# Kernel optimization log

Hardware: AMD Instinct MI355X
Metric: run time of the kernel (lower is better)

## Reference

```python
"""Hybrid decoder layer with parallel head groups (Hymba-style integration).

One trunk layer, then a final RMSNorm:
  h = x + W_out [ ConvGroup(z) || gMLPGroup(z) ],  z = RMSNorm(x) @ W_in + b_in
  h = h + CrossAttn(RMSNorm(h), RMSNorm(mem))      (4 heads, 256 memory tokens)
  h = h + SwiGLU(RMSNorm(h))
  y = RMSNorm(h)
ConvGroup : Conformer conv module: GLU -> causal depthwise conv (width 31)
            -> LayerNorm over channels -> swish (its final pointwise projection
            is the conv block of the shared output projection W_out).
gMLPGroup : GELU channel projection split into u, v; LayerNorm(v); per-head
            causal (lower-triangular) 128x128 position mixing inside chunks of
            128 positions; output u * (W_s v + b).
Inputs : x (BATCH, SEQ, D_MODEL) float32, mem (BATCH, MEM_LEN, D_MODEL) float32,
         plus all learned parameters.
Output : (BATCH, SEQ, D_MODEL).
"""
import jax, jax.numpy as jnp
from jax import lax

D_MODEL = 1024
BATCH = 4
SEQ = 4096
DEPTH = 1

MIX_WIDTH = D_MODEL
CONV_WIDTH = MIX_WIDTH // 2
CONV_KERNEL = 31
GM_WIDTH = MIX_WIDTH - CONV_WIDTH
GM_HEADS = 8
GM_HEAD_DIM = GM_WIDTH // GM_HEADS
CHUNK = 128
IN_COLS = 2 * CONV_WIDTH + 2 * GM_WIDTH
MEM_LEN = 256
XA_HEADS = 4
XA_HEAD_DIM = D_MODEL // XA_HEADS
FFN_HIDDEN = ((8 * D_MODEL // 3 + 255) // 256) * 256
RMS_EPS = 1e-6
LN_EPS = 1e-5


def rmsnorm(x, g):
    xf = x.astype(jnp.float32)
    y = xf * lax.rsqrt(jnp.mean(xf * xf, axis=-1, keepdims=True) + RMS_EPS)
    return (y * g.astype(jnp.float32)).astype(x.dtype)


def layernorm(x, g, b):
    xf = x.astype(jnp.float32)
    mu = jnp.mean(xf, axis=-1, keepdims=True)
    var = jnp.mean(jnp.square(xf - mu), axis=-1, keepdims=True)
    y = (xf - mu) * lax.rsqrt(var + LN_EPS)
    return (y * g.astype(jnp.float32) + b.astype(jnp.float32)).astype(x.dtype)


def causal_depthwise_conv(a, w, b):
    k, c = w.shape
    a_pad = jnp.pad(a, ((0, 0), (k - 1, 0), (0, 0)))
    y = lax.conv_general_dilated(
        a_pad, w[:, None, :], window_strides=(1,), padding='VALID',
        dimension_numbers=('NWC', 'WIO', 'NWC'), feature_group_count=c)
    return y + b


def conformer_conv_group(za, zg, conv_w, conv_b, ln_g, ln_b):
    a = za * jax.nn.sigmoid(zg)
    a = causal_depthwise_conv(a, conv_w, conv_b)
    a = layernorm(a, ln_g, ln_b)
    return jax.nn.silu(a)


def gmlp_group(zu, zv, ln_g, ln_b, w_s, b_s):
    u = jax.nn.gelu(zu)
    v = layernorm(jax.nn.gelu(zv), ln_g, ln_b)
    bsz, s, _ = v.shape
    vh = v.reshape(bsz, s // CHUNK, CHUNK, GM_HEADS, GM_HEAD_DIM)
    mask = jnp.tril(jnp.ones((CHUNK, CHUNK), dtype=bool))
    ws = jnp.where(mask[None], w_s, jnp.zeros_like(w_s))
    mixed = jnp.einsum('hts,bnshd->bnthd', ws, vh)
    mixed = mixed + b_s.T[None, None, :, :, None]
    return u * mixed.reshape(bsz, s, GM_WIDTH)


def cross_attention(hn, mn, wq, wkv, wo):
    bsz, s, _ = hn.shape
    q = (hn @ wq).reshape(bsz, s, XA_HEADS, XA_HEAD_DIM)
    kv = mn @ wkv
    k, v = jnp.split(kv, 2, axis=-1)
    k = k.reshape(bsz, MEM_LEN, XA_HEADS, XA_HEAD_DIM)
    v = v.reshape(bsz, MEM_LEN, XA_HEADS, XA_HEAD_DIM)
    scale = XA_HEAD_DIM ** -0.5
    scores = jnp.einsum('bshd,bmhd->bhsm', q, k).astype(jnp.float32) * scale
    p = jax.nn.softmax(scores, axis=-1).astype(v.dtype)
    o = jnp.einsum('bhsm,bmhd->bshd', p, v).reshape(bsz, s, D_MODEL)
    return o @ wo


def swiglu(hn, w_gate_up, w_down):
    gu = hn @ w_gate_up
    g, u = jnp.split(gu, 2, axis=-1)
    return (jax.nn.silu(g) * u) @ w_down


def setup_inputs(seed: int = 0) -> dict:
    key = jax.random.key(seed)
    ks = jax.random.split(key, 24)
    f32 = jnp.float32

    def nrm(k, shape, scale):
        return jax.random.normal(k, shape, f32) * scale

    def gain(k, n):
        return jnp.ones((n,), f32) + 0.05 * jax.random.normal(k, (n,), f32)

    return {
        "x": nrm(ks[0], (BATCH, SEQ, D_MODEL), 1.0),
        "mem": nrm(ks[1], (BATCH, MEM_LEN, D_MODEL), 1.0),
        "norm_mix_g": gain(ks[2], D_MODEL),
        "w_in": nrm(ks[3], (D_MODEL, IN_COLS), D_MODEL ** -0.5),
        "b_in": nrm(ks[4], (IN_COLS,), 0.02),
        "conv_w": nrm(ks[5], (CONV_KERNEL, CONV_WIDTH), CONV_KERNEL ** -0.5),
        "conv_b": nrm(ks[6], (CONV_WIDTH,), 0.02),
        "conv_ln_g": gain(ks[7], CONV_WIDTH),
        "conv_ln_b": nrm(ks[8], (CONV_WIDTH,), 0.02),
        "gm_ln_g": gain(ks[9], GM_WIDTH),
        "gm_ln_b": nrm(ks[10], (GM_WIDTH,), 0.02),
        "gm_w_s": nrm(ks[11], (GM_HEADS, CHUNK, CHUNK), CHUNK ** -0.5),
        "gm_b_s": jnp.ones((GM_HEADS, CHUNK), f32) + 0.1 * jax.random.normal(ks[12], (GM_HEADS, CHUNK), f32),
        "w_out": nrm(ks[13], (MIX_WIDTH, D_MODEL), MIX_WIDTH ** -0.5),
        "norm_xa_g": gain(ks[14], D_MODEL),
        "mem_norm_g": gain(ks[15], D_MODEL),
        "xa_wq": nrm(ks[16], (D_MODEL, D_MODEL), D_MODEL ** -0.5),
        "xa_wkv": nrm(ks[17], (D_MODEL, 2 * D_MODEL), D_MODEL ** -0.5),
        "xa_wo": nrm(ks[18], (D_MODEL, D_MODEL), D_MODEL ** -0.5),
        "norm_ffn_g": gain(ks[19], D_MODEL),
        "ffn_w_gate_up": nrm(ks[20], (D_MODEL, 2 * FFN_HIDDEN), D_MODEL ** -0.5),
        "ffn_w_down": nrm(ks[21], (FFN_HIDDEN, D_MODEL), FFN_HIDDEN ** -0.5),
        "final_norm_g": gain(ks[22], D_MODEL),
    }


def reference(x, mem, norm_mix_g, w_in, b_in, conv_w, conv_b, conv_ln_g, conv_ln_b,
              gm_ln_g, gm_ln_b, gm_w_s, gm_b_s, w_out, norm_xa_g, mem_norm_g,
              xa_wq, xa_wkv, xa_wo, norm_ffn_g, ffn_w_gate_up, ffn_w_down,
              final_norm_g):
    h = x
    mn = rmsnorm(mem, mem_norm_g)
    for _ in range(DEPTH):
        hn = rmsnorm(h, norm_mix_g)
        z = hn @ w_in + b_in
        za, zg, zu, zv = jnp.split(
            z, [CONV_WIDTH, 2 * CONV_WIDTH, 2 * CONV_WIDTH + GM_WIDTH], axis=-1)
        conv_out = conformer_conv_group(za, zg, conv_w, conv_b, conv_ln_g, conv_ln_b)
        gm_out = gmlp_group(zu, zv, gm_ln_g, gm_ln_b, gm_w_s, gm_b_s)
        h = h + jnp.concatenate([conv_out, gm_out], axis=-1) @ w_out
        h = h + cross_attention(rmsnorm(h, norm_xa_g), mn, xa_wq, xa_wkv, xa_wo)
        h = h + swiglu(rmsnorm(h, norm_ffn_g), ffn_w_gate_up, ffn_w_down)
    return rmsnorm(h, final_norm_g)
```

## Files before the change

kernel.hip:

```cpp
#include <hip/hip_runtime.h>
#include <hip/hip_cooperative_groups.h>
#include <cstdio>
#include <cstdint>
namespace cg = cooperative_groups;

#define LAS __attribute__((address_space(3)))
typedef unsigned short bf16_t;
typedef short bf16x8 __attribute__((ext_vector_type(8)));
typedef float f32x4 __attribute__((ext_vector_type(4)));
typedef float f32x2 __attribute__((ext_vector_type(2)));
typedef unsigned u32x4 __attribute__((ext_vector_type(4)));
typedef unsigned u32x2 __attribute__((ext_vector_type(2)));

constexpr int D = 1024, NB = 4, SEQ = 4096, M = NB * SEQ, CW = 512, GW = 512, CHUNK = 128, MEML = 256, MR = NB * MEML, FF = 2816;
constexpr float RMS_EPS = 1e-6f, LN_EPS = 1e-5f;
constexpr float LOG2E = 1.4426950408889634f;
constexpr float QSCALE = 0.0625f * LOG2E;

constexpr size_t MiB = 1u << 20;
constexpr size_t WS_BT1 = 0 * MiB;
constexpr size_t WS_WOUT = 4 * MiB;
constexpr size_t WS_WQ = 6 * MiB;
constexpr size_t WS_WKV = 8 * MiB;
constexpr size_t WS_WO = 12 * MiB;
constexpr size_t WS_WGU = 14 * MiB;
constexpr size_t WS_WD = 25 * MiB;
constexpr size_t WS_WSB = 31 * MiB;
constexpr size_t WS_MN = 32 * MiB;
constexpr size_t WS_KM = 34 * MiB;
constexpr size_t WS_VT = 36 * MiB;
constexpr size_t WS_SSQ1 = 38 * MiB, WS_SSQ2 = 39 * MiB, WS_SSQ3 = 40 * MiB;
constexpr size_t WS_HB = 48 * MiB;
constexpr size_t WS_HN = 80 * MiB;
constexpr size_t WS_AGLU = 112 * MiB;
constexpr size_t WS_U = 128 * MiB;
constexpr size_t WS_GVT = 144 * MiB;
constexpr size_t WS_Q = 112 * MiB;
constexpr size_t WS_ACT = 80 * MiB;
constexpr int LDS_BYTES = 147456;


constexpr size_t WS_CTL = 41 * MiB;
constexpr size_t CTL_ZERO_BYTES = 32768;
#define XB_TMO      128
#define XB_XCNT(j)  (256  + 64 * (j))
#define XB_XSUB(j)  (1280 + 64 * (j))
#define XB_XGEN(j)  (2304 + 64 * (j))
#define XB_TOP      3328
#define XB_TOPGEN   3392
#define XB_SPIN_CAP (1u << 18)
__device__ __forceinline__ unsigned xb_ld(unsigned* p)              { return __hip_atomic_load(p, __ATOMIC_RELAXED, __HIP_MEMORY_SCOPE_AGENT); }
__device__ __forceinline__ unsigned xb_add(unsigned* p, unsigned v) { return __hip_atomic_fetch_add(p, v, __ATOMIC_RELAXED, __HIP_MEMORY_SCOPE_AGENT); }
__device__ __forceinline__ unsigned xb_xcc_id() { return (unsigned)__builtin_amdgcn_s_getreg((3 << 11) | 20) & 0xFu; }
#define XB_SPIN(cond, bar) do { unsigned _sp = 0; while (cond) { __builtin_amdgcn_s_sleep(1); \
    if ((++_sp & 255u) == 0u) { if (xb_ld(&(bar)[XB_TMO])) break; if (_sp > XB_SPIN_CAP) { atomicAdd(&(bar)[XB_TMO], 1u); break; } } } } while (0)
struct XcdBarrier { unsigned* bar; unsigned x; volatile LAS unsigned* st; };
__device__ __forceinline__ XcdBarrier xcd_barrier_post(unsigned* bar, volatile LAS unsigned* st) {
    XcdBarrier b; b.bar = bar; b.x = xb_xcc_id(); b.st = st;
    if (threadIdx.x == 0) (void)xb_add(&bar[XB_XCNT(b.x)], 1u);
    return b;
}
__device__ __forceinline__ void xcd_barrier_complete(unsigned* bar, unsigned x, unsigned& nloc, unsigned& nx) {
    const unsigned G = gridDim.x * gridDim.y * gridDim.z;
    unsigned sum, cnt, mine, sp = 0u;
    for (;;) {
        sum = 0u; cnt = 0u; mine = 0u;
// ... 144 lines not shown
        }
        if (wr == 0) PG8_BAR;
        E(acc, cur, wr, wc, fr, fq);
        if (!has_next) break;
#pragma unroll
        for (int a = 0; a < 2; ++a)
#pragma unroll
            for (int b = 0; b < 2; ++b)
#pragma unroll
                for (int m = 0; m < 4; ++m)
#pragma unroll
                    for (int n = 0; n < 2; ++n) acc[a][b][m][n] = (f32x4){0.f, 0.f, 0.f, 0.f};
        cur = nxt; cA = nA; cB = nB; ++ui;
        if (wr == 1) PG8_BAR;
    }
    PG8_WAIT_V(0);
    PG8_BAR;
#undef PG8_SA
#undef PG8_SB
#undef PG8_STAGE
#undef PG8_LDA
#undef PG8_LDB
#undef PG8_MMA
#undef PG8_WAIT_V
#undef PG8_WAIT_L
#undef PG8_BAR
#undef PG8_SCHED
}
}
using pg8::Unit;

#define EPI_ROW(ai, m) (un.pm * 256 + (ai) * 128 + wr * 64 + (m) * 16 + fr)
struct EpiP1 {
    bf16_t* aglu; bf16_t* u; bf16_t* gvT; const float* b_in;
    __device__ __forceinline__ void operator()(const f32x4 (&acc)[2][2][4][2], const Unit& un, int wr, int wc, int fr, int fq) const {
        if (un.kind == 0) {
            const int c0 = un.pn * 128 + wc * 32 + 8 * fq;
            f32x4 ba[2], bg[2];
#pragma unroll
            for (int n = 0; n < 2; ++n) { ba[n] = *(const f32x4*)(b_in + c0 + 4 * n); bg[n] = *(const f32x4*)(b_in + 512 + c0 + 4 * n); }
#pragma unroll
            for (int ai = 0; ai < 2; ++ai)
#pragma unroll
                for (int m = 0; m < 4; ++m) {
                    f32x4 v[2];
#pragma unroll
                    for (int n = 0; n < 2; ++n) { const f32x4 za = acc[ai][0][m][n] + ba[n], zg = acc[ai][1][m][n] + bg[n];
#pragma unroll
                        for (int j = 0; j < 4; j += 2) { const f32x2 sg = sigmoid2_(zg[j], zg[j + 1]); v[n][j] = za[j] * sg[0]; v[n][j + 1] = za[j + 1] * sg[1]; } }
                    *(u32x4*)(aglu + (size_t)EPI_ROW(ai, m) * CW + c0) = pack8(v[0], v[1]);
                }
        } else if (un.kind == 1) {
#pragma unroll
            for (int bj = 0; bj < 2; ++bj) {
                const int cu = un.pn * 256 + bj * 128 + wc * 32 + 8 * fq;
                f32x4 bb[2];
#pragma unroll
                for (int n = 0; n < 2; ++n) bb[n] = *(const f32x4*)(b_in + 1024 + cu + 4 * n);
#pragma unroll
                for (int ai = 0; ai < 2; ++ai)
#pragma unroll
                    for (int m = 0; m < 4; ++m) {
                        f32x4 v[2];
#pragma unroll
                        for (int n = 0; n < 2; ++n) { const f32x4 z = acc[ai][bj][m][n] + bb[n];
#pragma unroll
                            for (int j = 0; j < 4; j += 2) { const f32x2 ge = gelu2_(z[j], z[j + 1]); v[n][j] = ge[0]; v[n][j + 1] = ge[1]; } }
                        *(u32x4*)(u + (size_t)EPI_ROW(ai, m) * GW + cu) = pack8(v[0], v[1]);
                    }
            }
        } else {
#pragma unroll
            for (int ai = 0; ai < 2; ++ai)
#pragma unroll
                for (int m = 0; m < 4; ++m) {
                    const int ch = EPI_ROW(ai, m);
                    const float bb = b_in[1536 + ch];
#pragma unroll
                    for (int bj = 0; bj < 2; ++bj) {
                        const int tok = un.pn * 256 + bj * 128 + wc * 32 + 8 * fq;
                        f32x4 v[2];
#pragma unroll
                        for (int n = 0; n < 2; ++n)
#pragma unroll
                            for (int j = 0; j < 4; j += 2) { const f32x2 ge = gelu2_(acc[ai][bj][m][n][j] + bb, acc[ai][bj][m][n][j + 1] + bb); v[n][j] = ge[0]; v[n][j + 1] = ge[1]; }
                        *(u32x4*)(gvT + (size_t)ch * M + tok) = pack8(v[0], v[1]);
                    }
                }
        }
    }
};
struct EpiKV {
    bf16_t* o0; bf16_t* o1;
    __device__ __forceinline__ void operator()(const f32x4 (&acc)[2][2][4][2], const Unit& un, int wr, int wc, int fr, int fq) const {
        bf16_t* o = un.kind == 0 ? o0 : o1;
#pragma unroll
        for (int ai = 0; ai < 2; ++ai)
#pragma unroll
            for (int m = 0; m < 4; ++m)
#pragma unroll
                for (int bj = 0; bj < 2; ++bj)
                    *(u32x4*)(o + (size_t)EPI_ROW(ai, m) * 1024 + un.pn * 256 + bj * 128 + wc * 32 + 8 * fq) = pack8(acc[ai][bj][m][0], acc[ai][bj][m][1]);
    }
};
template <bool RES_BF16> struct EpiRes {
    const float* resf; bf16_t* hb; float* ssq;
    __device__ __forceinline__ void operator()(const f32x4 (&acc)[2][2][4][2], const Unit& un, int wr, int wc, int fr, int fq) const {
        const size_t off0 = (size_t)(un.pm * 256 + wr * 64 + fr) * D + un.pn * 256 + wc * 32 + 8 * fq;
        if (RES_BF16) {
            u32x4 hv[2][4][2];
#pragma unroll
            for (int ai = 0; ai < 2; ++ai)
#pragma unroll
                for (int m = 0; m < 4; ++m)
#pragma unroll
                    for (int bj = 0; bj < 2; ++bj) hv[ai][m][bj] = *(const u32x4*)(hb + off0 + (size_t)(ai * 128 + m * 16) * D + bj * 128);
#pragma unroll
            for (int ai = 0; ai < 2; ++ai)
#pragma unroll
                for (int m = 0; m < 4; ++m) {
                    float ss = 0.f;
#pragma unroll
                    for (int bj = 0; bj < 2; ++bj) {
                        const u32x4 h4 = hv[ai][m][bj];
                        const f32x4 v0 = acc[ai][bj][m][0] + (f32x4){bf_lo(h4.x), bf_hi(h4.x), bf_lo(h4.y), bf_hi(h4.y)}, v1 = acc[ai][bj][m][1] + (f32x4){bf_lo(h4.z), bf_hi(h4.z), bf_lo(h4.w), bf_hi(h4.w)};
                        *(u32x4*)(hb + off0 + (size_t)(ai * 128 + m * 16) * D + bj * 128) = pack8(v0, v1);
                        ss += (v0[0] * v0[0] + v0[1] * v0[1]) + (v0[2] * v0[2] + v0[3] * v0[3]) + (v1[0] * v1[0] + v1[1] * v1[1]) + (v1[2] * v1[2] + v1[3] * v1[3]);
                    }
                    ss += __shfl_xor(ss, 16); ss += __shfl_xor(ss, 32);
                    if (fq == 0) ssq[(size_t)EPI_ROW(ai, m) * 16 + un.pn * 4 + wc] = ss;
                }
        } else {
#pragma unroll
            for (int aim = 0; aim < 4; ++aim) {
                const int ai = aim >> 1;
                f32x4 rv[4][2][2];
#pragma unroll
                for (int m = 2 * (aim & 1); m < 2 * (aim & 1) + 2; ++m)
#pragma unroll
                    for (int bj = 0; bj < 2; ++bj) { const float* p = resf + off0 + (size_t)(ai * 128 + m * 16) * D + bj * 128; rv[m][bj][0] = *(const f32x4*)p; rv[m][bj][1] = *(const f32x4*)(p + 4); }
#pragma unroll
                for (int m = 2 * (aim & 1); m < 2 * (aim & 1) + 2; ++m) {
                    float ss = 0.f;
#pragma unroll
                    for (int bj = 0; bj < 2; ++bj) {
                        const f32x4 v0 = acc[ai][bj][m][0] + rv[m][bj][0], v1 = acc[ai][bj][m][1] + rv[m][bj][1];
                        *(u32x4*)(hb + off0 + (size_t)(ai * 128 + m * 16) * D + bj * 128) = pack8(v0, v1);
                        ss += (v0[0] * v0[0] + v0[1] * v0[1]) + (v0[2] * v0[2] + v0[3] * v0[3]) + (v1[0] * v1[0] + v1[1] * v1[1]) + (v1[2] * v1[2] + v1[3] * v1[3]);
                    }
                    ss += __shfl_xor(ss, 16); ss += __shfl_xor(ss, 32);
                    if (fq == 0) ssq[(size_t)EPI_ROW(ai, m) * 16 + un.pn * 4 + wc] = ss;
                }
                asm volatile("" ::: "memory");
            }
        }
    }
};
struct EpiFinal {
    const bf16_t* hb; float* out; float* ssqp; unsigned* cnt; const float* g;
    __device__ __forceinline__ void operator()(f32x4 (&acc)[2][2][4][2], const Unit& un, int wr, int wc, int fr, int fq) const {
        const size_t off0 = (size_t)(un.pm * 256 + wr * 64 + fr) * D + un.pn * 256 + wc * 32 + 8 * fq;
        {
            u32x4 hv[2][4][2];
#pragma unroll
            for (int ai = 0; ai < 2; ++ai)
#pragma unroll
                for (int m = 0; m < 4; ++m)
#pragma unroll
                    for (int bj = 0; bj < 2; ++bj) hv[ai][m][bj] = *(const u32x4*)(hb + off0 + (size_t)(ai * 128 + m * 16) * D + bj * 128);
#pragma unroll
            for (int ai = 0; ai < 2; ++ai)
#pragma unroll
                for (int m = 0; m < 4; ++m) {
// ... 127 lines not shown
    const f32x4* xr = (const f32x4*)xrow + lane; const f32x4* gr = (const f32x4*)g + lane;
    f32x4 v[8]; float s0 = 0.f, s1 = 0.f;
#pragma unroll
    for (int j = 0; j < 8; ++j) v[j] = xr[64 * j];
#pragma unroll
    for (int j = 0; j < 4; ++j) { s0 += (v[j][0] * v[j][0] + v[j][1] * v[j][1]) + (v[j][2] * v[j][2] + v[j][3] * v[j][3]); s1 += (v[4 + j][0] * v[4 + j][0] + v[4 + j][1] * v[4 + j][1]) + (v[4 + j][2] * v[4 + j][2] + v[4 + j][3] * v[4 + j][3]); }
    const float r0 = 1.0f / sqrtf(wave_sum(s0) * (1.0f / D) + RMS_EPS), r1 = 1.0f / sqrtf(wave_sum(s1) * (1.0f / D) + RMS_EPS);
    u32x2* o8 = (u32x2*)orow + lane;
#pragma unroll
    for (int j = 0; j < 4; ++j) { const f32x4 gg = gr[64 * j]; u32x2 w;
        w.x = cvt_pk_bf16(v[j][0] * r0 * gg[0], v[j][1] * r0 * gg[1]); w.y = cvt_pk_bf16(v[j][2] * r0 * gg[2], v[j][3] * r0 * gg[3]); o8[64 * j] = w;
        w.x = cvt_pk_bf16(v[4 + j][0] * r1 * gg[0], v[4 + j][1] * r1 * gg[1]); w.y = cvt_pk_bf16(v[4 + j][2] * r1 * gg[2], v[4 + j][3] * r1 * gg[3]); o8[256 + 64 * j] = w; }
}
__device__ __forceinline__ void rms_row4_to_bf16(const float* xrow, const float* g, bf16_t* orow, int lane) {
    const f32x4* xr = (const f32x4*)xrow + lane; const f32x4* gr = (const f32x4*)g + lane;
    f32x4 v[16]; float ss[4];
#pragma unroll
    for (int j = 0; j < 16; ++j) v[j] = xr[64 * j];
#pragma unroll
    for (int r = 0; r < 4; ++r) { float s = 0.f;
#pragma unroll
        for (int j = 0; j < 4; ++j) s += (v[4 * r + j][0] * v[4 * r + j][0] + v[4 * r + j][1] * v[4 * r + j][1]) + (v[4 * r + j][2] * v[4 * r + j][2] + v[4 * r + j][3] * v[4 * r + j][3]);
        ss[r] = s; }
#pragma unroll
    for (int o = 1; o < 64; o <<= 1) {
#pragma unroll
        for (int r = 0; r < 4; ++r) ss[r] += __shfl_xor(ss[r], o); }
    u32x2* o8 = (u32x2*)orow + lane;
#pragma unroll
    for (int j = 0; j < 4; ++j) { const f32x4 gg = gr[64 * j];
#pragma unroll
        for (int r = 0; r < 4; ++r) { const float rr = 1.0f / sqrtf(ss[r] * (1.0f / D) + RMS_EPS); const f32x4 x = v[4 * r + j]; u32x2 w;
            w.x = cvt_pk_bf16(x[0] * rr * gg[0], x[1] * rr * gg[1]); w.y = cvt_pk_bf16(x[2] * rr * gg[2], x[3] * rr * gg[3]); o8[256 * r + 64 * j] = w; } }
}
__device__ __forceinline__ void p0_prologue(const Args& a, LAS unsigned char* lds, int bid, int G, int wid, int lane) {
    LAS float* scr = (LAS float*)(lds + wid * 16384);
    const int gw = bid * 8 + wid, NGW = G * 8;
    unsigned char* ws = a.ws;
    constexpr int I0 = 16 * 64, I1 = 16 * 32, I3 = 16 * 64;
    constexpr int NITEMS = I0 + I1 + I3;
    for (int it = gw; it < NITEMS; it += NGW) {
        int r = it;
        if (r < I0) { const int nb = r % 64, kb = r / 64, n0 = nb * 32; int dr = n0;
            if (n0 < 1024) { const int half = n0 / 512, c = n0 % 512; dr = 256 * (c / 128) + 128 * half + (c % 128); }
            p0_transpose_item(a.in[3], 2048, (bf16_t*)(ws + WS_BT1), 1024, dr, nullptr, scr, kb * 64, n0, lane); continue; } r -= I0;
        if (r < I1) { p0_transpose_item(a.in[13], 1024, (bf16_t*)(ws + WS_WOUT), 1024, (r % 32) * 32, nullptr, scr, (r / 32) * 64, (r % 32) * 32, lane); continue; } r -= I1;
        p0_transpose_item(a.in[17], 2048, (bf16_t*)(ws + WS_WKV), 1024, (r % 64) * 32, nullptr, scr, (r / 64) * 64, (r % 64) * 32, lane);
    }
    for (int m = 4 * gw; m < M; m += 4 * NGW) rms_row4_to_bf16(a.in[0] + (size_t)m * D, a.in[2], (bf16_t*)(ws + WS_HN) + (size_t)m * D, lane);
    for (int m = gw; m < MR; m += NGW) rms_row_to_bf16(a.in[1] + (size_t)m * D, a.in[15], (bf16_t*)(ws + WS_MN) + (size_t)m * D, lane);
    for (int rr = gw; rr < 8 * 128; rr += NGW) {
        const int t = rr & 127; const f32x2 wv = *(const f32x2*)(a.in[11] + (size_t)rr * 128 + 2 * lane);
        ((unsigned*)(ws + WS_WSB))[(size_t)rr * 64 + lane] = cvt_pk_bf16(2 * lane <= t ? wv[0] : 0.f, 2 * lane + 1 <= t ? wv[1] : 0.f);
    }
}
struct LwItem { const float* wp; const float* gk; bf16_t* wt; int N, K, k0; };
__device__ __forceinline__ LwItem lw_decode(const Args& a, unsigned char* ws, int it, int lane) {
    constexpr int I2 = 16 * 32, I4 = 16 * 32, I5 = 16 * 176;
    const float* W; const float* gk = nullptr; bf16_t* WT; int N, K = 1024, k0, n0, dr;
    if (it < I2) { W = a.in[16]; gk = a.in[14]; WT = (bf16_t*)(ws + WS_WQ); N = 1024; k0 = (it / 32) * 64; n0 = (it % 32) * 32; dr = n0; }
    else if (it < I2 + I4) { const int r = it - I2; W = a.in[18]; WT = (bf16_t*)(ws + WS_WO); N = 1024; k0 = (r / 32) * 64; n0 = (r % 32) * 32; dr = n0; }
    else if (it < I2 + I4 + I5) { const int r = it - I2 - I4; W = a.in[20]; gk = a.in[19]; WT = (bf16_t*)(ws + WS_WGU); N = 2 * FF; k0 = (r / 176) * 64; n0 = (r % 176) * 32;
        const int half = n0 / FF, c = n0 % FF; dr = 256 * (c / 128) + 128 * half + (c % 128); }
    else { const int r = it - I2 - I4 - I5; W = a.in[21]; WT = (bf16_t*)(ws + WS_WD); N = 1024; K = FF; k0 = (r / 32) * 64; n0 = (r % 32) * 32; dr = n0; }
    LwItem d; d.wp = W + (size_t)(k0 + (lane >> 5)) * N + n0 + (lane & 31); d.gk = gk; d.wt = WT + (size_t)dr * K + k0; d.N = N; d.K = K; d.k0 = k0; return d;
}
__device__ __forceinline__ void late_weights(const Args& a, LAS unsigned char* lds, int gw, int NGW, int wid, int lane) {
    LAS float* scr = (LAS float*)(lds + wid * 16384);
    unsigned char* ws = a.ws;
    constexpr int NITEMS = 16 * 32 + 16 * 32 + 16 * 176 + 44 * 32;
    if (gw >= NITEMS) return;
    LwItem cur = lw_decode(a, ws, gw, lane);
    float v[32];
#pragma unroll
    for (int i = 0; i < 32; ++i) v[i] = cur.wp[(size_t)(2 * i) * cur.N];
    for (int it = gw; it < NITEMS; it += NGW) {
        const bool has_next = it + NGW < NITEMS;
        LwItem nxt = cur; float nv[32];
        if (has_next) { nxt = lw_decode(a, ws, it + NGW, lane);
#pragma unroll
            for (int i = 0; i < 32; ++i) nv[i] = nxt.wp[(size_t)(2 * i) * nxt.N]; }
        if (cur.gk) { const float gv = cur.gk[cur.k0 + lane];
#pragma unroll
            for (int i = 0; i < 32; ++i) v[i] *= __shfl(gv, 2 * i + (lane >> 5)); }
#pragma unroll
        for (int i = 0; i < 32; ++i) scr[(2 * i + (lane >> 5)) * 33 + (lane & 31)] = v[i];
        asm volatile("s_waitcnt lgkmcnt(0)" ::: "memory");
        const int c = lane & 7;
#pragma unroll
        for (int j = 0; j < 4; ++j) { const int n = (lane >> 3) + 8 * j; const LAS float* sp = scr + (8 * c) * 33 + n;
            u32x4 o; o.x = cvt_pk_bf16(sp[0 * 33], sp[1 * 33]); o.y = cvt_pk_bf16(sp[2 * 33], sp[3 * 33]); o.z = cvt_pk_bf16(sp[4 * 33], sp[5 * 33]); o.w = cvt_pk_bf16(sp[6 * 33], sp[7 * 33]);
            *(u32x4*)(cur.wt + (size_t)n * cur.K + 8 * c) = o; }
        asm volatile("s_waitcnt lgkmcnt(0)" ::: "memory");
        if (has_next) {
#pragma unroll
            for (int i = 0; i < 32; ++i) v[i] = nv[i];
            cur = nxt; }
    }
}

template <int NT> __device__ __forceinline__ void conv_unit(const Args& a, LAS unsigned char* lds, int unit, int tid, int wid, int lane) {
    unsigned char* ws = a.ws;
    const bf16_t* aglu = (const bf16_t*)(ws + WS_AGLU); const bf16_t* ub = (const bf16_t*)(ws + WS_U); const bf16_t* gvT = (const bf16_t*)(ws + WS_GVT);
    const bf16_t* wsb = (const bf16_t*)(ws + WS_WSB); bf16_t* mix = (bf16_t*)(ws + WS_HN);
    const int t0 = unit * NT, p0 = t0 & (SEQ - 1);
    constexpr int HT = NT / 2, NB = NT / 16;
    {
        const int cp = tid & 255, th = tid >> 8;
        f32x2 w[31];
#pragma unroll
        for (int k = 0; k < 31; ++k) w[k] = *(const f32x2*)(a.in[5] + k * CW + 2 * cp);
        const f32x2 cb = *(const f32x2*)(a.in[6] + 2 * cp);
        const int base = t0 + HT * th;
        const int pbase = p0 + HT * th;
        const unsigned* arow = (const unsigned*)aglu + cp;
        f32x2 win[38];
#pragma unroll
        for (int i = 0; i < 30; ++i) { const bool ok = (pbase - 30 + i) >= 0; const unsigned v = ok ? arow[(size_t)(base - 30 + i) * 256] : 0u; win[i] = (f32x2){bf_lo(v), bf_hi(v)}; }
        unsigned nx[8], nx2[8];
#pragma unroll
        for (int i = 0; i < 8; ++i) nx[i] = arow[(size_t)(base + i) * 256];
#pragma unroll
        for (int i = 0; i < 8; ++i) nx2[i] = arow[(size_t)(base + 8 + i) * 256];
        for (int blk = 0; blk < NB; ++blk) {
#pragma unroll
            for (int i = 0; i < 8; ++i) win[30 + i] = (f32x2){bf_lo(nx[i]), bf_hi(nx[i])};
#pragma unroll
            for (int i = 0; i < 8; ++i) nx[i] = nx2[i];
            if (blk < NB - 2) {
#pragma unroll
                for (int i = 0; i < 8; ++i) nx2[i] = arow[(size_t)(base + 8 * (blk + 2) + i) * 256];
            }
#pragma unroll
            for (int o = 0; o < 8; ++o) {
                f32x2 s = cb;
#pragma unroll
                for (int k = 0; k < 31; ++k) s += w[k] * win[o + k];
                *(LAS unsigned*)(lds + (size_t)(HT * th + 8 * blk + o) * 1024 + cp * 4) = cvt_pk_bf16(s[0], s[1]);
            }
#pragma unroll
            for (int i = 0; i < 30; ++i) win[i] = win[i + 8];
        }
    }
    __syncthreads();
    {
        f32x4 g0 = *(const f32x4*)(a.in[7] + 8 * lane), g1 = *(const f32x4*)(a.in[7] + 8 * lane + 4);
        f32x4 b0 = *(const f32x4*)(a.in[8] + 8 * lane), b1 = *(const f32x4*)(a.in[8] + 8 * lane + 4);
        for (int i = 0; i < NT / 8; ++i) {
            const int tok = wid * (NT / 8) + i;
            const u32x4 raw = *(const LAS u32x4*)(lds + (size_t)tok * 1024 + lane * 16);
            f32x4 x0 = {bf_lo(raw.x), bf_hi(raw.x), bf_lo(raw.y), bf_hi(raw.y)}, x1 = {bf_lo(raw.z), bf_hi(raw.z), bf_lo(raw.w), bf_hi(raw.w)};
            const float mean = wave_sum((x0[0] + x0[1]) + (x0[2] + x0[3]) + (x1[0] + x1[1]) + (x1[2] + x1[3])) * (1.0f / CW);
            x0 = x0 - mean; x1 = x1 - mean;
            const float var = wave_sum((x0[0] * x0[0] + x0[1] * x0[1]) + (x0[2] * x0[2] + x0[3] * x0[3]) + (x1[0] * x1[0] + x1[1] * x1[1]) + (x1[2] * x1[2] + x1[3] * x1[3])) * (1.0f / CW);
            const float rstd = 1.0f / sqrtf(var + LN_EPS);
            f32x4 y0 = x0 * rstd * g0 + b0, y1 = x1 * rstd * g1 + b1;
#pragma unroll
            for (int j = 0; j < 4; ++j) { y0[j] = siluf_(y0[j]); y1[j] = siluf_(y1[j]); }
            *(u32x4*)(mix + (size_t)(t0 + tok) * D + 8 * lane) = pack8(y0, y1);
        }
    }
    __syncthreads();
}
__device__ __forceinline__ void gmlp_unit(const Args& a, LAS unsigned char* lds, int chunk, int tid, int wid, int lane) {
    unsigned char* ws = a.ws;
    const bf16_t* ub = (const bf16_t*)(ws + WS_U); const bf16_t* gvT = (const bf16_t*)(ws + WS_GVT);
    const bf16_t* wsb = (const bf16_t*)(ws + WS_WSB); bf16_t* mix = (bf16_t*)(ws + WS_HN);
    const int t0 = chunk * CHUNK;
    constexpr int LDG = 264;
    LAS unsigned char* part = lds + 512 * LDG;
    LAS f32x2* stat = (LAS f32x2*)(lds + 512 * LDG + 8192);
    const int h = wid, fr = lane & 15, fq = lane >> 4;
    bf16x8 Bf[20];
    const bf16_t* wb = wsb + (size_t)(h * 128 + fr) * 128 + 8 * fq;
    {
        int n = 0;
#pragma unroll
        for (int ks = 0; ks < 2; ++ks)
#pragma unroll
            for (int tb = 0; tb < 4; ++tb) { if (tb < 2 * ks) continue; Bf[n++] = *(const bf16x8*)(wb + (size_t)(16 * tb) * 128 + 32 * ks); }
    }
    const bf16_t* ubase = ub + (size_t)(t0 + fr) * GW + 64 * h + 4 * fq;
    u32x2 uu[2][4][4];
#pragma unroll
    for (int tb = 0; tb < 4; ++tb)
#pragma unroll
        for (int db = 0; db < 4; ++db) uu[0][tb][db] = *(const u32x2*)(ubase + (size_t)(16 * tb) * GW + 16 * db);
    {
        const bf16_t* gp = gvT + (size_t)(tid >> 4) * M + t0 + (tid & 15) * 8;
        LAS unsigned char* lp = lds + (tid >> 4) * LDG + (tid & 15) * 16;
        u32x4 tr[16];
#pragma unroll
        for (int p = 0; p < 16; ++p) tr[p] = *(const u32x4*)(gp + (size_t)(32 * p) * M);
#pragma unroll
        for (int p = 0; p < 16; ++p) *(LAS u32x4*)(lp + 32 * p * LDG) = tr[p];
    }
    __syncthreads();
    {
        const int tg = tid & 15, cgp = tid >> 4;
        float sm[8], sq[8];
// ... 73 lines not shown
                    for (int tb = 0; tb < 4; ++tb) { if (4 + tb < 2 * ks) continue; Bf[n++] = *(const bf16x8*)(wb + (size_t)(16 * (4 + tb)) * 128 + 32 * ks); }
                asm volatile("" ::: "memory");
            }
#pragma unroll
            for (int tb = 0; tb < 4; ++tb) {
                const float bs = a.in[12][h * 128 + 16 * (4 * th + tb) + fr];
#pragma unroll
                for (int db = 0; db < 4; ++db) {
                    u32x2 o; o.x = cvt_pk_bf16(bf_lo(uu[th][tb][db].x) * (acc[db][tb][0] + bs), bf_hi(uu[th][tb][db].x) * (acc[db][tb][1] + bs));
                    o.y = cvt_pk_bf16(bf_lo(uu[th][tb][db].y) * (acc[db][tb][2] + bs), bf_hi(uu[th][tb][db].y) * (acc[db][tb][3] + bs));
                    *(u32x2*)(obase + (size_t)(16 * (4 * th + tb)) * D + 16 * db) = o;
                }
            }
        }
    }
}

__device__ __forceinline__ void attn_unit(LAS unsigned char* lds, const bf16_t* q, const bf16_t* Km, const bf16_t* Vt, bf16_t* o, int pm, int h, int tid, int wid, int lane) {
    constexpr int LDK = 544, LDV = 528;
    const int fr = lane & 15, fq = lane >> 4, b = pm >> 4, row0 = pm * 256 + wid * 32;
    {
        const bf16_t* kg = Km + (size_t)(b * 256 + (tid >> 5)) * 1024 + h * 256 + (tid & 31) * 8;
        LAS unsigned char* kl = lds + (tid >> 5) * LDK + (tid & 31) * 16;
#pragma unroll
        for (int half = 0; half < 2; ++half) {
            u32x4 kr[8];
#pragma unroll
            for (int i = 0; i < 8; ++i) kr[i] = *(const u32x4*)(kg + (size_t)(half * 8 + i) * 16 * 1024);
#pragma unroll
            for (int i = 0; i < 8; ++i) *(LAS u32x4*)(kl + (half * 8 + i) * 16 * LDK) = kr[i];
        }
    }
    __syncthreads();
    const bf16_t* qbase = q + (size_t)(row0 + fr) * D + h * 256 + 8 * fq;
    bf16x8 Pf[2][8]; float inv[2];
    u32x4 vr[8];
    const bf16_t* vg = Vt + (size_t)(h * 256 + (tid >> 5)) * 1024 + b * 256 + (tid & 31) * 8;
#pragma unroll
    for (int qb = 0; qb < 2; ++qb) {
        if (qb == 1) {
#pragma unroll
            for (int i = 0; i < 8; ++i) vr[i] = *(const u32x4*)(vg + (size_t)i * 16 * 1024);
        }
        bf16x8 Qf[8];
#pragma unroll
        for (int ks = 0; ks < 8; ++ks) Qf[ks] = *(const bf16x8*)(qbase + (size_t)(16 * qb) * D + 32 * ks);
        f32x4 S[16];
#pragma unroll
        for (int kb = 0; kb < 16; ++kb) S[kb] = (f32x4){0.f, 0.f, 0.f, 0.f};
        bf16x8 kf[2][4];
        const LAS unsigned char* kbase = lds + fr * LDK + fq * 16;
#pragma unroll
        for (int k4 = 0; k4 < 4; ++k4) kf[0][k4] = *(const LAS bf16x8*)(kbase + 64 * k4);
#pragma unroll
        for (int it = 0; it < 32; ++it) {
            if (it < 31) {
#pragma unroll
                for (int k4 = 0; k4 < 4; ++k4) kf[(it + 1) & 1][k4] = *(const LAS bf16x8*)(kbase + 16 * ((it + 1) >> 1) * LDK + 64 * (4 * ((it + 1) & 1) + k4));
            }
#pragma unroll
            for (int k4 = 0; k4 < 4; ++k4) S[it >> 1] = __builtin_amdgcn_mfma_f32_16x16x32_bf16(kf[it & 1][k4], Qf[4 * (it & 1) + k4], S[it >> 1], 0, 0, 0);
#pragma unroll
            for (int k4 = 0; k4 < 4; ++k4) { __builtin_amdgcn_sched_group_barrier(0x100, 1, 0); __builtin_amdgcn_sched_group_barrier(0x008, 1, 0); }
            __builtin_amdgcn_sched_barrier(0);
        }
        float mx = -3.0e38f;
#pragma unroll
        for (int kb = 0; kb < 16; ++kb) mx = fmaxf(fmaxf(fmaxf(S[kb][0], S[kb][1]), fmaxf(S[kb][2], S[kb][3])), mx);
        mx = fmaxf(mx, __shfl_xor(mx, 16)); mx = fmaxf(mx, __shfl_xor(mx, 32));
        float sum = 0.f;
#pragma unroll
        for (int kb = 0; kb < 16; ++kb)
#pragma unroll
            for (int j = 0; j < 4; ++j) { const float p = __builtin_amdgcn_exp2f(S[kb][j] - mx); S[kb][j] = p; sum += p; }
        sum += __shfl_xor(sum, 16); sum += __shfl_xor(sum, 32);
        inv[qb] = 1.0f / sum;
#pragma unroll
        for (int ks = 0; ks < 8; ++ks) { const u32x4 w = pack8(S[2 * ks], S[2 * ks + 1]); Pf[qb][ks] = __builtin_bit_cast(bf16x8, w); }
        asm volatile("" ::: "memory");
    }
    __syncthreads();
    {
        LAS unsigned char* vl = lds + (tid >> 5) * LDV + (tid & 31) * 16;
        u32x4 kr[8];
#pragma unroll
        for (int i = 0; i < 8; ++i) kr[i] = *(const u32x4*)(vg + (size_t)(8 + i) * 16 * 1024);
#pragma unroll
        for (int i = 0; i < 8; ++i) *(LAS u32x4*)(vl + i * 16 * LDV) = vr[i];
#pragma unroll
        for (int i = 0; i < 8; ++i) *(LAS u32x4*)(vl + (8 + i) * 16 * LDV) = kr[i];
    }
    __syncthreads();
    const LAS unsigned char* vbase = lds + fr * LDV + fq * 8;
    bf16_t* obase = o + (size_t)(row0 + fr) * D + h * 256 + 4 * fq;
#pragma unroll
    for (int dh = 0; dh < 2; ++dh) {
        f32x4 O[2][8];
#pragma unroll
        for (int qb = 0; qb < 2; ++qb)
#pragma unroll
            for (int db = 0; db < 8; ++db) O[qb][db] = (f32x4){0.f, 0.f, 0.f, 0.f};
        u32x2 vlo[2][4], vhi[2][4];
#pragma unroll
        for (int k4 = 0; k4 < 4; ++k4) { const LAS unsigned char* vp = vbase + 128 * dh * LDV + 64 * k4; vlo[0][k4] = *(const LAS u32x2*)vp; vhi[0][k4] = *(const LAS u32x2*)(vp + 32); }
#pragma unroll
        for (int it = 0; it < 16; ++it) {
            if (it < 15) {
#pragma unroll
                for (int k4 = 0; k4 < 4; ++k4) { const LAS unsigned char* vp = vbase + (128 * dh + 16 * ((it + 1) >> 1)) * LDV + 64 * (4 * ((it + 1) & 1) + k4); vlo[(it + 1) & 1][k4] = *(const LAS u32x2*)vp; vhi[(it + 1) & 1][k4] = *(const LAS u32x2*)(vp + 32); }
            }
#pragma unroll
            for (int k4 = 0; k4 < 4; ++k4) {
                const u32x4 w = {vlo[it & 1][k4].x, vlo[it & 1][k4].y, vhi[it & 1][k4].x, vhi[it & 1][k4].y}; const bf16x8 vf = __builtin_bit_cast(bf16x8, w);
#pragma unroll
                for (int qb = 0; qb < 2; ++qb) O[qb][it >> 1] = __builtin_amdgcn_mfma_f32_16x16x32_bf16(vf, Pf[qb][4 * (it & 1) + k4], O[qb][it >> 1], 0, 0, 0);
            }
#pragma unroll
            for (int k4 = 0; k4 < 4; ++k4) { __builtin_amdgcn_sched_group_barrier(0x100, 2, 0); __builtin_amdgcn_sched_group_barrier(0x008, 2, 0); }
            __builtin_amdgcn_sched_barrier(0);
        }
#pragma unroll
        for (int qb = 0; qb < 2; ++qb)
#pragma unroll
            for (int db = 0; db < 8; ++db) {
                const f32x4 v = O[qb][db] * inv[qb]; u32x2 w; w.x = cvt_pk_bf16(v[0], v[1]); w.y = cvt_pk_bf16(v[2], v[3]);
                *(u32x2*)(obase + (size_t)(16 * qb) * D + 128 * dh + 16 * db) = w;
            }
    }
    __syncthreads();
}

#define PHASE_ARGS const Args& a, LAS unsigned char* lds, unsigned char* ws, int tid, int wid, int lane, int bid, int G
#define PHASE_CALL a, lds, ws, tid, wid, lane, bid, G
constexpr size_t TS1024 = (size_t)256 * 1024 * 2;

__device__ __forceinline__ void phase_p1(PHASE_ARGS) {
    pg8::Sched S{}; S.G = G; S.c = bid; S.tstep = TS1024;
    S.A0 = (const char*)(ws + WS_HN); S.B0 = (const char*)(ws + WS_BT1); S.nM0 = 64; S.nN0 = 4;
    S.A1 = (const char*)(ws + WS_HN); S.B1 = (const char*)(ws + WS_BT1) + (size_t)1024 * 2048; S.nM1 = 64; S.nN1 = 2;
    S.A2 = (const char*)(ws + WS_BT1) + (size_t)1536 * 2048; S.B2 = (const char*)(ws + WS_HN); S.nM2 = 2; S.nN2 = 64;
    EpiP1 E{(bf16_t*)(ws + WS_AGLU), (bf16_t*)(ws + WS_U), (bf16_t*)(ws + WS_GVT), a.in[4]};
    pg8::gemm_phase(lds, 1024, S, E);
}
__device__ __forceinline__ void phase_p2(PHASE_ARGS) {
    conv_unit<64>(a, lds, bid, tid, wid, lane);
    if (bid < 128) {
        gmlp_unit(a, lds, bid, tid, wid, lane);
    } else if (bid < 160) {
        pg8::Sched S{}; S.G = 32; S.c = bid - 128; S.tstep = TS1024;
        S.A0 = (const char*)(ws + WS_MN); S.B0 = (const char*)(ws + WS_WKV); S.nM0 = 4; S.nN0 = 4;
        S.A1 = (const char*)(ws + WS_WKV) + (size_t)1024 * 2048; S.B1 = (const char*)(ws + WS_MN); S.nM1 = 4; S.nN1 = 4;
        EpiKV E{(bf16_t*)(ws + WS_KM), (bf16_t*)(ws + WS_VT)};
        pg8::gemm_phase(lds, 1024, S, E);
    } else {
        late_weights(a, lds, (bid - 160) * 8 + wid, 96 * 8, wid, lane);
    }
}
__device__ __forceinline__ void phase_p3(PHASE_ARGS) {
    pg8::Sched S{}; S.G = G; S.c = bid; S.tstep = TS1024;
    S.A0 = (const char*)(ws + WS_HN); S.B0 = (const char*)(ws + WS_WOUT); S.nM0 = 64; S.nN0 = 4;
    EpiRes<false> E{a.in[0], (bf16_t*)(ws + WS_HB), (float*)(ws + WS_SSQ1)};
    pg8::gemm_phase(lds, 1024, S, E);
}
__device__ __forceinline__ void phase_p4(PHASE_ARGS) {
    pg8::Sched S{}; S.G = 1 << 20; S.c = bid; S.tstep = TS1024;
    S.A0 = (const char*)(ws + WS_HB); S.B0 = (const char*)(ws + WS_WQ); S.nM0 = 64; S.nN0 = 4;
    Unit un; S.next(0, un);
    EpiQ E{(bf16_t*)(ws + WS_Q), (const float*)(ws + WS_SSQ1)};
    pg8::gemm_phase(lds, 1024, S, E);
    asm volatile("s_waitcnt vmcnt(0)" ::: "memory");
    __syncthreads();
    attn_unit(lds, (const bf16_t*)(ws + WS_Q), (const bf16_t*)(ws + WS_KM), (const bf16_t*)(ws + WS_VT), (bf16_t*)(ws + WS_HN), un.pm, un.pn, tid, wid, lane);
}
__device__ __forceinline__ void phase_p5(PHASE_ARGS) {
    pg8::Sched S{}; S.G = G; S.c = bid; S.tstep = TS1024;
    S.A0 = (const char*)(ws + WS_HN); S.B0 = (const char*)(ws + WS_WO); S.nM0 = 64; S.nN0 = 4;
    EpiRes<true> E{nullptr, (bf16_t*)(ws + WS_HB), (float*)(ws + WS_SSQ2)};
    pg8::gemm_phase(lds, 1024, S, E);
}
__device__ __forceinline__ void phase_p6(PHASE_ARGS) {
    pg8::Sched S{}; S.G = G; S.c = bid; S.tstep = TS1024;
    S.A0 = (const char*)(ws + WS_HB); S.B0 = (const char*)(ws + WS_WGU); S.nM0 = 64; S.nN0 = 22;
    EpiGU E{(bf16_t*)(ws + WS_ACT), (const float*)(ws + WS_SSQ2)};
    pg8::gemm_phase(lds, 1024, S, E);
}
__device__ __forceinline__ void phase_p7(PHASE_ARGS) {
    pg8::Sched S{}; S.G = G; S.c = bid; S.tstep = (size_t)256 * FF * 2;
    S.A0 = (const char*)(ws + WS_ACT); S.B0 = (const char*)(ws + WS_WD); S.nM0 = 64; S.nN0 = 4;
    EpiFinal E{(const bf16_t*)(ws + WS_HB), a.out, (float*)(ws + WS_SSQ3), (unsigned*)(ws + WS_CTL + 16384), a.in[22]};
    pg8::gemm_phase(lds, FF, S, E);
}
__global__ void __launch_bounds__(512, 2) fwd_mega(Args a) {
    extern __shared__ __attribute__((aligned(16))) unsigned char lds_raw[];
    LAS unsigned char* lds = (LAS unsigned char*)lds_raw;
    cg::grid_group grid = cg::this_grid();
    const int tid = threadIdx.x, wid = __builtin_amdgcn_readfirstlane(tid >> 6), lane = tid & 63, bid = blockIdx.x, G = gridDim.x;
    unsigned char* ws = a.ws;
    if (tid < 2) ((volatile LAS unsigned*)(lds + LDS_BYTES - 64))[tid] = 0u;
    __syncthreads();
    const XcdBarrier xbar = xcd_barrier_post((unsigned*)(ws + WS_CTL), (volatile LAS unsigned*)(lds + LDS_BYTES - 64));
    if (a.never != 0) grid.sync();
#define GRID_BAR() xcd_barrier(xbar)
    { p0_prologue(a, lds, bid, G, wid, lane); }
    GRID_BAR();
    phase_p1(PHASE_CALL); GRID_BAR();
    { phase_p2(PHASE_CALL);
    } GRID_BAR();
    phase_p3(PHASE_CALL); GRID_BAR();
    { phase_p4(PHASE_CALL); } GRID_BAR();
    { phase_p5(PHASE_CALL); } GRID_BAR();
// ... 25 lines not shown
```

Measured before the change: 584.4 us.

## Store bf16 x with per-row rms scale, defer RMSNorm to P1 epilogue

The prologue now writes x as plain bf16 plus a per-row reciprocal RMS, instead of the normalized activations. The norm gain is folded into the transposed W_in, and the row scale is applied in the P1 GEMM epilogue. The mix buffer moves to its own region, so the P3 residual can read the bf16 x copy instead of re-reading fp32 x, halving that residual traffic. The attention V staging is also reorganized to drop a register prefetch. The cost is that the P3 residual is now rounded to bf16, which lowers the precision of h.

New measurement: 574.2 us. About the same (-1.8%).

```diff
diff --git a/kernel.hip b/kernel.hip
--- a/kernel.hip
+++ b/kernel.hip
@@ -32,6 +32,8 @@
 constexpr size_t WS_SSQ1 = 38 * MiB, WS_SSQ2 = 39 * MiB, WS_SSQ3 = 40 * MiB;
 constexpr size_t WS_HB = 48 * MiB;
 constexpr size_t WS_HN = 80 * MiB;
+constexpr size_t WS_MIX = 176 * MiB;
+constexpr size_t WS_RX = 42 * MiB;
 constexpr size_t WS_AGLU = 112 * MiB;
 constexpr size_t WS_U = 128 * MiB;
 constexpr size_t WS_GVT = 144 * MiB;
@@ -242,7 +244,7 @@
 
 #define EPI_ROW(ai, m) (un.pm * 256 + (ai) * 128 + wr * 64 + (m) * 16 + fr)
 struct EpiP1 {
-    bf16_t* aglu; bf16_t* u; bf16_t* gvT; const float* b_in;
+    bf16_t* aglu; bf16_t* u; bf16_t* gvT; const float* b_in; const float* rx;
     __device__ __forceinline__ void operator()(const f32x4 (&acc)[2][2][4][2], const Unit& un, int wr, int wc, int fr, int fq) const {
         if (un.kind == 0) {
             const int c0 = un.pn * 128 + wc * 32 + 8 * fq;
@@ -253,9 +255,9 @@
             for (int ai = 0; ai < 2; ++ai)
 #pragma unroll
                 for (int m = 0; m < 4; ++m) {
-                    f32x4 v[2];
-#pragma unroll
-                    for (int n = 0; n < 2; ++n) { const f32x4 za = acc[ai][0][m][n] + ba[n], zg = acc[ai][1][m][n] + bg[n];
+                    f32x4 v[2]; const float rs = rx[EPI_ROW(ai, m)];
+#pragma unroll
+                    for (int n = 0; n < 2; ++n) { const f32x4 za = acc[ai][0][m][n] * rs + ba[n], zg = acc[ai][1][m][n] * rs + bg[n];
 #pragma unroll
                         for (int j = 0; j < 4; j += 2) { const f32x2 sg = sigmoid2_(zg[j], zg[j + 1]); v[n][j] = za[j] * sg[0]; v[n][j + 1] = za[j + 1] * sg[1]; } }
                     *(u32x4*)(aglu + (size_t)EPI_ROW(ai, m) * CW + c0) = pack8(v[0], v[1]);
@@ -271,15 +273,20 @@
                 for (int ai = 0; ai < 2; ++ai)
 #pragma unroll
                     for (int m = 0; m < 4; ++m) {
-                        f32x4 v[2];
-#pragma unroll
-                        for (int n = 0; n < 2; ++n) { const f32x4 z = acc[ai][bj][m][n] + bb[n];
+                        f32x4 v[2]; const float rs = rx[EPI_ROW(ai, m)];
+#pragma unroll
+                        for (int n = 0; n < 2; ++n) { const f32x4 z = acc[ai][bj][m][n] * rs + bb[n];
 #pragma unroll
                             for (int j = 0; j < 4; j += 2) { const f32x2 ge = gelu2_(z[j], z[j + 1]); v[n][j] = ge[0]; v[n][j + 1] = ge[1]; } }
                         *(u32x4*)(u + (size_t)EPI_ROW(ai, m) * GW + cu) = pack8(v[0], v[1]);
                     }
             }
         } else {
+            f32x4 rt[2][2];
+#pragma unroll
+            for (int bj = 0; bj < 2; ++bj)
+#pragma unroll
+                for (int n = 0; n < 2; ++n) rt[bj][n] = *(const f32x4*)(rx + un.pn * 256 + bj * 128 + wc * 32 + 8 * fq + 4 * n);
 #pragma unroll
             for (int ai = 0; ai < 2; ++ai)
 #pragma unroll
@@ -293,7 +300,7 @@
 #pragma unroll
                         for (int n = 0; n < 2; ++n)
 #pragma unroll
-                            for (int j = 0; j < 4; j += 2) { const f32x2 ge = gelu2_(acc[ai][bj][m][n][j] + bb, acc[ai][bj][m][n][j + 1] + bb); v[n][j] = ge[0]; v[n][j + 1] = ge[1]; }
+                            for (int j = 0; j < 4; j += 2) { const f32x2 ge = gelu2_(acc[ai][bj][m][n][j] * rt[bj][n][j] + bb, acc[ai][bj][m][n][j + 1] * rt[bj][n][j + 1] + bb); v[n][j] = ge[0]; v[n][j + 1] = ge[1]; }
                         *(u32x4*)(gvT + (size_t)ch * M + tok) = pack8(v[0], v[1]);
                     }
                 }
@@ -314,7 +321,7 @@
     }
 };
 template <bool RES_BF16> struct EpiRes {
-    const float* resf; bf16_t* hb; float* ssq;
+    const bf16_t* resb; bf16_t* hb; float* ssq;
     __device__ __forceinline__ void operator()(const f32x4 (&acc)[2][2][4][2], const Unit& un, int wr, int wc, int fr, int fq) const {
         const size_t off0 = (size_t)(un.pm * 256 + wr * 64 + fr) * D + un.pn * 256 + wc * 32 + 8 * fq;
         if (RES_BF16) {
@@ -324,7 +331,7 @@
 #pragma unroll
                 for (int m = 0; m < 4; ++m)
 #pragma unroll
-                    for (int bj = 0; bj < 2; ++bj) hv[ai][m][bj] = *(const u32x4*)(hb + off0 + (size_t)(ai * 128 + m * 16) * D + bj * 128);
+                    for (int bj = 0; bj < 2; ++bj) hv[ai][m][bj] = *(const u32x4*)(resb + off0 + (size_t)(ai * 128 + m * 16) * D + bj * 128);
 #pragma unroll
             for (int ai = 0; ai < 2; ++ai)
 #pragma unroll
@@ -348,7 +355,7 @@
 #pragma unroll
                 for (int m = 2 * (aim & 1); m < 2 * (aim & 1) + 2; ++m)
 #pragma unroll
-                    for (int bj = 0; bj < 2; ++bj) { const float* p = resf + off0 + (size_t)(ai * 128 + m * 16) * D + bj * 128; rv[m][bj][0] = *(const f32x4*)p; rv[m][bj][1] = *(const f32x4*)(p + 4); }
+                    for (int bj = 0; bj < 2; ++bj) { const float* p = (const float*)resb + off0 + (size_t)(ai * 128 + m * 16) * D + bj * 128; rv[m][bj][0] = *(const f32x4*)p; rv[m][bj][1] = *(const f32x4*)(p + 4); }
 #pragma unroll
                 for (int m = 2 * (aim & 1); m < 2 * (aim & 1) + 2; ++m) {
                     float ss = 0.f;
@@ -542,6 +549,24 @@
 #pragma unroll
         for (int r = 0; r < 4; ++r) { const float rr = 1.0f / sqrtf(ss[r] * (1.0f / D) + RMS_EPS); const f32x4 x = v[4 * r + j]; u32x2 w;
             w.x = cvt_pk_bf16(x[0] * rr * gg[0], x[1] * rr * gg[1]); w.y = cvt_pk_bf16(x[2] * rr * gg[2], x[3] * rr * gg[3]); o8[256 * r + 64 * j] = w; } }
+}
+__device__ __forceinline__ void x_row4_to_bf16(const float* xrow, bf16_t* orow, float* rx, int lane) {
+    const f32x4* xr = (const f32x4*)xrow + lane;
+    f32x4 v[16]; float ss[4];
+#pragma unroll
+    for (int j = 0; j < 16; ++j) v[j] = xr[64 * j];
+    u32x2* o8 = (u32x2*)orow + lane;
+#pragma unroll
+    for (int r = 0; r < 4; ++r) { float s = 0.f;
+#pragma unroll
+        for (int j = 0; j < 4; ++j) { const f32x4 x = v[4 * r + j]; s += (x[0] * x[0] + x[1] * x[1]) + (x[2] * x[2] + x[3] * x[3]);
+            u32x2 w; w.x = cvt_pk_bf16(x[0], x[1]); w.y = cvt_pk_bf16(x[2], x[3]); o8[256 * r + 64 * j] = w; }
+        ss[r] = s; }
+#pragma unroll
+    for (int o = 1; o < 64; o <<= 1) {
+#pragma unroll
+        for (int r = 0; r < 4; ++r) ss[r] += __shfl_xor(ss[r], o); }
+    if (lane < 4) rx[lane] = 1.0f / sqrtf((lane == 0 ? ss[0] : lane == 1 ? ss[1] : lane == 2 ? ss[2] : ss[3]) * (1.0f / D) + RMS_EPS);
 }
 __device__ __forceinline__ void p0_prologue(const Args& a, LAS unsigned char* lds, int bid, int G, int wid, int lane) {
     LAS float* scr = (LAS float*)(lds + wid * 16384);
@@ -553,11 +578,11 @@
         int r = it;
         if (r < I0) { const int nb = r % 64, kb = r / 64, n0 = nb * 32; int dr = n0;
             if (n0 < 1024) { const int half = n0 / 512, c = n0 % 512; dr = 256 * (c / 128) + 128 * half + (c % 128); }
-            p0_transpose_item(a.in[3], 2048, (bf16_t*)(ws + WS_BT1), 1024, dr, nullptr, scr, kb * 64, n0, lane); continue; } r -= I0;
+            p0_transpose_item(a.in[3], 2048, (bf16_t*)(ws + WS_BT1), 1024, dr, a.in[2], scr, kb * 64, n0, lane); continue; } r -= I0;
         if (r < I1) { p0_transpose_item(a.in[13], 1024, (bf16_t*)(ws + WS_WOUT), 1024, (r % 32) * 32, nullptr, scr, (r / 32) * 64, (r % 32) * 32, lane); continue; } r -= I1;
         p0_transpose_item(a.in[17], 2048, (bf16_t*)(ws + WS_WKV), 1024, (r % 64) * 32, nullptr, scr, (r / 64) * 64, (r % 64) * 32, lane);
     }
-    for (int m = 4 * gw; m < M; m += 4 * NGW) rms_row4_to_bf16(a.in[0] + (size_t)m * D, a.in[2], (bf16_t*)(ws + WS_HN) + (size_t)m * D, lane);
+    for (int m = 4 * gw; m < M; m += 4 * NGW) x_row4_to_bf16(a.in[0] + (size_t)m * D, (bf16_t*)(ws + WS_HN) + (size_t)m * D, (float*)(ws + WS_RX) + m, lane);
     for (int m = gw; m < MR; m += NGW) rms_row_to_bf16(a.in[1] + (size_t)m * D, a.in[15], (bf16_t*)(ws + WS_MN) + (size_t)m * D, lane);
     for (int rr = gw; rr < 8 * 128; rr += NGW) {
         const int t = rr & 127; const f32x2 wv = *(const f32x2*)(a.in[11] + (size_t)rr * 128 + 2 * lane);
@@ -612,7 +637,7 @@
 template <int NT> __device__ __forceinline__ void conv_unit(const Args& a, LAS unsigned char* lds, int unit, int tid, int wid, int lane) {
     unsigned char* ws = a.ws;
     const bf16_t* aglu = (const bf16_t*)(ws + WS_AGLU); const bf16_t* ub = (const bf16_t*)(ws + WS_U); const bf16_t* gvT = (const bf16_t*)(ws + WS_GVT);
-    const bf16_t* wsb = (const bf16_t*)(ws + WS_WSB); bf16_t* mix = (bf16_t*)(ws + WS_HN);
+    const bf16_t* wsb = (const bf16_t*)(ws + WS_WSB); bf16_t* mix = (bf16_t*)(ws + WS_MIX);
     const int t0 = unit * NT, p0 = t0 & (SEQ - 1);
     constexpr int HT = NT / 2, NB = NT / 16;
     {
@@ -675,7 +700,7 @@
 __device__ __forceinline__ void gmlp_unit(const Args& a, LAS unsigned char* lds, int chunk, int tid, int wid, int lane) {
     unsigned char* ws = a.ws;
     const bf16_t* ub = (const bf16_t*)(ws + WS_U); const bf16_t* gvT = (const bf16_t*)(ws + WS_GVT);
-    const bf16_t* wsb = (const bf16_t*)(ws + WS_WSB); bf16_t* mix = (bf16_t*)(ws + WS_HN);
+    const bf16_t* wsb = (const bf16_t*)(ws + WS_WSB); bf16_t* mix = (bf16_t*)(ws + WS_MIX);
     const int t0 = chunk * CHUNK;
     constexpr int LDG = 264;
     LAS unsigned char* part = lds + 512 * LDG;
@@ -815,16 +840,10 @@
         }
     }
     __syncthreads();
+    bf16x8 Pf[2][8]; float inv[2];
     const bf16_t* qbase = q + (size_t)(row0 + fr) * D + h * 256 + 8 * fq;
-    bf16x8 Pf[2][8]; float inv[2];
-    u32x4 vr[8];
-    const bf16_t* vg = Vt + (size_t)(h * 256 + (tid >> 5)) * 1024 + b * 256 + (tid & 31) * 8;
 #pragma unroll
     for (int qb = 0; qb < 2; ++qb) {
-        if (qb == 1) {
-#pragma unroll
-            for (int i = 0; i < 8; ++i) vr[i] = *(const u32x4*)(vg + (size_t)i * 16 * 1024);
-        }
         bf16x8 Qf[8];
 #pragma unroll
         for (int ks = 0; ks < 8; ++ks) Qf[ks] = *(const bf16x8*)(qbase + (size_t)(16 * qb) * D + 32 * ks);
@@ -864,14 +883,16 @@
     }
     __syncthreads();
     {
+        const bf16_t* vg = Vt + (size_t)(h * 256 + (tid >> 5)) * 1024 + b * 256 + (tid & 31) * 8;
         LAS unsigned char* vl = lds + (tid >> 5) * LDV + (tid & 31) * 16;
-        u32x4 kr[8];
-#pragma unroll
-        for (int i = 0; i < 8; ++i) kr[i] = *(const u32x4*)(vg + (size_t)(8 + i) * 16 * 1024);
-#pragma unroll
-        for (int i = 0; i < 8; ++i) *(LAS u32x4*)(vl + i * 16 * LDV) = vr[i];
-#pragma unroll
-        for (int i = 0; i < 8; ++i) *(LAS u32x4*)(vl + (8 + i) * 16 * LDV) = kr[i];
+#pragma unroll
+        for (int half = 0; half < 2; ++half) {
+            u32x4 kr[8];
+#pragma unroll
+            for (int i = 0; i < 8; ++i) kr[i] = *(const u32x4*)(vg + (size_t)(half * 8 + i) * 16 * 1024);
+#pragma unroll
+            for (int i = 0; i < 8; ++i) *(LAS u32x4*)(vl + (half * 8 + i) * 16 * LDV) = kr[i];
+        }
     }
     __syncthreads();
     const LAS unsigned char* vbase = lds + fr * LDV + fq * 8;
@@ -922,7 +943,7 @@
     S.A0 = (const char*)(ws + WS_HN); S.B0 = (const char*)(ws + WS_BT1); S.nM0 = 64; S.nN0 = 4;
     S.A1 = (const char*)(ws + WS_HN); S.B1 = (const char*)(ws + WS_BT1) + (size_t)1024 * 2048; S.nM1 = 64; S.nN1 = 2;
     S.A2 = (const char*)(ws + WS_BT1) + (size_t)1536 * 2048; S.B2 = (const char*)(ws + WS_HN); S.nM2 = 2; S.nN2 = 64;
-    EpiP1 E{(bf16_t*)(ws + WS_AGLU), (bf16_t*)(ws + WS_U), (bf16_t*)(ws + WS_GVT), a.in[4]};
+    EpiP1 E{(bf16_t*)(ws + WS_AGLU), (bf16_t*)(ws + WS_U), (bf16_t*)(ws + WS_GVT), a.in[4], (const float*)(ws + WS_RX)};
     pg8::gemm_phase(lds, 1024, S, E);
 }
 __device__ __forceinline__ void phase_p2(PHASE_ARGS) {
@@ -941,8 +962,8 @@
 }
 __device__ __forceinline__ void phase_p3(PHASE_ARGS) {
     pg8::Sched S{}; S.G = G; S.c = bid; S.tstep = TS1024;
-    S.A0 = (const char*)(ws + WS_HN); S.B0 = (const char*)(ws + WS_WOUT); S.nM0 = 64; S.nN0 = 4;
-    EpiRes<false> E{a.in[0], (bf16_t*)(ws + WS_HB), (float*)(ws + WS_SSQ1)};
+    S.A0 = (const char*)(ws + WS_MIX); S.B0 = (const char*)(ws + WS_WOUT); S.nM0 = 64; S.nN0 = 4;
+    EpiRes<true> E{(const bf16_t*)(ws + WS_HN), (bf16_t*)(ws + WS_HB), (float*)(ws + WS_SSQ1)};
     pg8::gemm_phase(lds, 1024, S, E);
 }
 __device__ __forceinline__ void phase_p4(PHASE_ARGS) {
@@ -958,7 +979,7 @@
 __device__ __forceinline__ void phase_p5(PHASE_ARGS) {
     pg8::Sched S{}; S.G = G; S.c = bid; S.tstep = TS1024;
     S.A0 = (const char*)(ws + WS_HN); S.B0 = (const char*)(ws + WS_WO); S.nM0 = 64; S.nN0 = 4;
-    EpiRes<true> E{nullptr, (bf16_t*)(ws + WS_HB), (float*)(ws + WS_SSQ2)};
+    EpiRes<true> E{(const bf16_t*)(ws + WS_HB), (bf16_t*)(ws + WS_HB), (float*)(ws + WS_SSQ2)};
     pg8::gemm_phase(lds, 1024, S, E);
 }
 __device__ __forceinline__ void phase_p6(PHASE_ARGS) {
```
